# Kernel tuning notes

Hardware: AMD Instinct MI355X
Metric: run time of the kernel (lower is better)

Reference implementation:

```python
"""Hybrid diffusion / flow-matching backbone: DEPTH interleaved layers over latent tokens with an un-noised context prefix.

Layer i uses token mixer (i mod 2): 0 = multi-head latent attention (low-rank KV, decoupled 2-D axial rotary key),
1 = multi-scale centred pooling mixer (PoolFormer style). Every layer is followed by a PEER product-key expert FFN.
Each sub-layer: h = x*(1+scale)+shift (adaLN from SiLU(c) or SiLU(c_ctx)), x <- LayerNorm(alpha*x + gate*sublayer(h)).

Inputs:  x (BATCH, SEQ, D_MODEL), c (BATCH, D_MODEL), ctx (BATCH, CTX_LEN, D_MODEL), c_ctx (D_MODEL,), plus weights.
Output:  latent stream (BATCH, SEQ, D_MODEL).
"""
import jax, jax.numpy as jnp
from jax import lax

D_MODEL = 1024
BATCH = 2
SEQ = 8192
DEPTH = 4

GRID_W = 64
CTX_LEN = 256
N_MIXERS = 2
N_MLA_LAYERS = (DEPTH + N_MIXERS - 1) // N_MIXERS
N_POOL_LAYERS = DEPTH // N_MIXERS
MLA_HEADS = 8
QK_NOPE_DIM = 128
QK_ROPE_DIM = 64
V_HEAD_DIM = 128
Q_LORA_RANK = 384
KV_LORA_RANK = 256
MLA_IN_DIM = Q_LORA_RANK + KV_LORA_RANK + QK_ROPE_DIM
ROPE_THETA = 10000.0
Q_BLOCK = 128
POOL_WINDOWS = (2, 4, 8, 16)
N_POOL_GROUPS = 4
POOL_GROUP_DIM = D_MODEL // N_POOL_GROUPS
PEER_HEADS = 8
PEER_N_KEYS = 128
PEER_N_EXPERTS = PEER_N_KEYS * PEER_N_KEYS
PEER_QUERY_DIM = 256
PEER_HALF = PEER_QUERY_DIM // 2
PEER_TOPK = 16
PEER_BLOCK = 128
LN_EPS = 1e-5
RMS_EPS = 1e-6
DEEPNORM_ALPHA = (2.0 * DEPTH) ** 0.25
DEEPNORM_BETA = (8.0 * DEPTH) ** -0.25
N_MOD = 6


def _layernorm(x, g, b):
    xf = x.astype(jnp.float32)
    mu = jnp.mean(xf, axis=-1, keepdims=True)
    var = jnp.mean(jnp.square(xf - mu), axis=-1, keepdims=True)
    return ((xf - mu) * lax.rsqrt(var + LN_EPS) * g + b).astype(x.dtype)


def _rmsnorm(x, g):
    xf = x.astype(jnp.float32)
    return (xf * lax.rsqrt(jnp.mean(jnp.square(xf), axis=-1, keepdims=True) + RMS_EPS) * g).astype(x.dtype)


def _axial_rope_tables(n_tokens):
    rows_n = n_tokens // GRID_W
    row = jnp.repeat(jnp.arange(rows_n), GRID_W).astype(jnp.float32)
    col = jnp.tile(jnp.arange(GRID_W), rows_n).astype(jnp.float32)
    n_freq = QK_ROPE_DIM // 4
    freqs = ROPE_THETA ** (-jnp.arange(n_freq, dtype=jnp.float32) / n_freq)
    ang = jnp.concatenate([row[:, None] * freqs, col[:, None] * freqs], axis=-1)
    return jnp.cos(ang), jnp.sin(ang)


def _apply_rope(x, cos, sin):
    half = x.shape[-1] // 2
    xf = x.astype(jnp.float32)
    x1, x2 = xf[..., :half], xf[..., half:]
    return jnp.concatenate([x1 * cos - x2 * sin, x1 * sin + x2 * cos], axis=-1).astype(x.dtype)


def _block_attention(q, k, v):
    b, s, h, dk = q.shape
    scale = dk ** -0.5
    qb = q.reshape(b, s // Q_BLOCK, Q_BLOCK, h, dk).transpose(1, 0, 2, 3, 4)

    def one(qblk):
        sc = jnp.einsum('bqhd,bkhd->bhqk', qblk, k, preferred_element_type=jnp.float32) * scale
        p = jax.nn.softmax(sc, axis=-1).astype(v.dtype)
        return jnp.einsum('bhqk,bkhd->bqhd', p, v)

    o = lax.map(one, qb)
    return o.transpose(1, 0, 2, 3, 4).reshape(b, s, h * v.shape[-1])


def _mla_qkv(h, rope, w_in, q_norm_g, kv_norm_g, w_uq, w_ukv, with_queries):
    b, l, _ = h.shape
    z = h @ w_in
    c_q = z[..., :Q_LORA_RANK]
    c_kv = z[..., Q_LORA_RANK:Q_LORA_RANK + KV_LORA_RANK]
    k_rope = z[..., Q_LORA_RANK + KV_LORA_RANK:]
    kv = (_rmsnorm(c_kv, kv_norm_g) @ w_ukv).reshape(b, l, MLA_HEADS, QK_NOPE_DIM + V_HEAD_DIM)
    k_nope, v = kv[..., :QK_NOPE_DIM], kv[..., QK_NOPE_DIM:]
    if rope is not None:
        cos, sin = rope
        k_rope = _apply_rope(k_rope, cos, sin)
    k = jnp.concatenate([k_nope, jnp.broadcast_to(k_rope[:, :, None, :], (b, l, MLA_HEADS, QK_ROPE_DIM))], axis=-1)
    if not with_queries:
        return None, k, v
    q = (_rmsnorm(c_q, q_norm_g) @ w_uq).reshape(b, l, MLA_HEADS, QK_NOPE_DIM + QK_ROPE_DIM)
    q_nope, q_rope = q[..., :QK_NOPE_DIM], q[..., QK_NOPE_DIM:]
    if rope is not None:
        q_rope = _apply_rope(q_rope, cos[:, None, :], sin[:, None, :])
    return jnp.concatenate([q_nope, q_rope], axis=-1), k, v


def _centred_mean_minus_self(x, window):
    b, l, ch = x.shape
    xf = x.astype(jnp.float32)
    cs = jnp.concatenate([jnp.zeros((b, 1, ch), jnp.float32), jnp.cumsum(xf, axis=1)], axis=1)
    t = jnp.arange(l)
    lo = jnp.clip(t - window // 2, 0, l)
    hi = jnp.clip(t + window // 2, 0, l)
    tot = jnp.take(cs, hi, axis=1) - jnp.take(cs, lo, axis=1)
    cnt = (hi - lo).astype(jnp.float32)[None, :, None]
    return (tot / cnt - xf).astype(x.dtype)


def _pool_mixer(h, w_in, w_grp, scale, w_out):
    b, l, _ = h.shape
    zg = (h @ w_in).reshape(b, l, N_POOL_GROUPS, POOL_GROUP_DIM)
    pooled = jnp.stack([_centred_mean_minus_self(zg[:, :, g], POOL_WINDOWS[g]) for g in range(N_POOL_GROUPS)], axis=2)
    y = jnp.einsum('blgc,gcd->blgd', pooled, w_grp).reshape(b, l, D_MODEL) * scale
    return y @ w_out


def _peer(h, w_q, k1, k2, u_tab, v_tab):
    b, l, d = h.shape
    q = (h @ w_q).reshape(b, l, PEER_HEADS, 2, PEER_HALF)
    s1 = jnp.einsum('blhc,hnc->blhn', q[..., 0, :], k1, preferred_element_type=jnp.float32)
    s2 = jnp.einsum('blhc,hnc->blhn', q[..., 1, :], k2, preferred_element_type=jnp.float32)
    v1, i1 = lax.top_k(s1, PEER_TOPK)
    v2, i2 = lax.top_k(s2, PEER_TOPK)
    cand_s = (v1[..., :, None] + v2[..., None, :]).reshape(b, l, PEER_HEADS, PEER_TOPK * PEER_TOPK)
    cand_i = (i1[..., :, None] * PEER_N_KEYS + i2[..., None, :]).reshape(b, l, PEER_HEADS, PEER_TOPK * PEER_TOPK)
    top_s, pos = lax.top_k(cand_s, PEER_TOPK)
    idx = jnp.take_along_axis(cand_i, pos, axis=-1)
    g = jax.nn.softmax(top_s, axis=-1).astype(h.dtype)
    n_blk = (b * l) // PEER_BLOCK
    n_sel = PEER_HEADS * PEER_TOPK
    hb = h.reshape(n_blk, PEER_BLOCK, d)
    ib = idx.reshape(n_blk, PEER_BLOCK, n_sel)
    gb = g.reshape(n_blk, PEER_BLOCK, n_sel)

    def one(args):
        hx, ix, gx = args
        u = jnp.take(u_tab, ix, axis=0)
        a = jax.nn.gelu(jnp.einsum('ted,td->te', u, hx), approximate=False)
        vv = jnp.take(v_tab, ix, axis=0)
        return jnp.einsum('te,ted->td', gx * a, vv)

    return lax.map(one, (hb, ib, gb)).reshape(b, l, d)


def _post_norm(x, y, gate, g, b):
    return _layernorm(DEEPNORM_ALPHA * x + gate * y, g, b)


def setup_inputs(seed: int = 0) -> dict:
    key = jax.random.key(seed)
    ks = jax.random.split(key, 24)
    nrm = lambda k, shp, s: jax.random.normal(k, shp, jnp.float32) * s
    D = D_MODEL
    return {
        "x": nrm(ks[0], (BATCH, SEQ, D), 1.0),
        "c": nrm(ks[1], (BATCH, D), 1.0),
        "ctx": nrm(ks[2], (BATCH, CTX_LEN, D), 1.0),
        "c_ctx": nrm(ks[3], (D,), 1.0),
        "w_mod": nrm(ks[4], (DEPTH, D, N_MOD * D), 0.5 * D ** -0.5),
        "b_mod": nrm(ks[5], (DEPTH, N_MOD * D), 0.02),
        "ln_g": 1.0 + nrm(ks[6], (DEPTH, 2, D), 0.05),
        "ln_b": nrm(ks[7], (DEPTH, 2, D), 0.02),
        "mla_w_in": nrm(ks[8], (N_MLA_LAYERS, D, MLA_IN_DIM), D ** -0.5),
        "mla_q_norm": 1.0 + nrm(ks[9], (N_MLA_LAYERS, Q_LORA_RANK), 0.05),
        "mla_kv_norm": 1.0 + nrm(ks[10], (N_MLA_LAYERS, KV_LORA_RANK), 0.05),
        "mla_w_uq": nrm(ks[11], (N_MLA_LAYERS, Q_LORA_RANK, MLA_HEADS * (QK_NOPE_DIM + QK_ROPE_DIM)), Q_LORA_RANK ** -0.5),
        "mla_w_ukv": nrm(ks[12], (N_MLA_LAYERS, KV_LORA_RANK, MLA_HEADS * (QK_NOPE_DIM + V_HEAD_DIM)), KV_LORA_RANK ** -0.5),
        "mla_w_o": nrm(ks[13], (N_MLA_LAYERS, MLA_HEADS * V_HEAD_DIM, D), DEEPNORM_BETA * (MLA_HEADS * V_HEAD_DIM) ** -0.5),
        "pool_w_in": nrm(ks[14], (N_POOL_LAYERS, D, D), D ** -0.5),
        "pool_w_grp": nrm(ks[15], (N_POOL_LAYERS, N_POOL_GROUPS, POOL_GROUP_DIM, POOL_GROUP_DIM), POOL_GROUP_DIM ** -0.5),
        "pool_scale": 1.0 + nrm(ks[16], (N_POOL_LAYERS, D), 0.1),
        "pool_w_out": nrm(ks[17], (N_POOL_LAYERS, D, D), DEEPNORM_BETA * D ** -0.5),
        "peer_w_q": nrm(ks[18], (DEPTH, D, PEER_HEADS * PEER_QUERY_DIM), D ** -0.5),
        "peer_k1": nrm(ks[19], (DEPTH, PEER_HEADS, PEER_N_KEYS, PEER_HALF), PEER_HALF ** -0.5),
        "peer_k2": nrm(ks[20], (DEPTH, PEER_HEADS, PEER_N_KEYS, PEER_HALF), PEER_HALF ** -0.5),
        "peer_u": nrm(ks[21], (DEPTH, PEER_N_EXPERTS, D), D ** -0.5),
        "peer_v": nrm(ks[22], (DEPTH, PEER_N_EXPERTS, D), DEEPNORM_BETA),
    }


def reference(x, c, ctx, c_ctx, w_mod, b_mod, ln_g, ln_b, mla_w_in, mla_q_norm, mla_kv_norm, mla_w_uq, mla_w_ukv, mla_w_o,
              pool_w_in, pool_w_grp, pool_scale, pool_w_out, peer_w_q, peer_k1, peer_k2, peer_u, peer_v):
    b, s, _ = x.shape
    rope = _axial_rope_tables(s)
    silu_c = jax.nn.silu(c)
    silu_ctx = jax.nn.silu(c_ctx)
    for i in range(DEPTH):
        mixer = i % N_MIXERS
        j = i // N_MIXERS
        ctx_needed = any(k % N_MIXERS == 0 for k in range(i + 1, DEPTH))
        ml = (silu_c @ w_mod[i] + b_mod[i])[:, None, :]
        mc = silu_ctx @ w_mod[i] + b_mod[i]
        sh1, sc1, g1, sh2, sc2, g2 = jnp.split(ml, N_MOD, axis=-1)
        csh1, csc1, cg1, csh2, csc2, cg2 = jnp.split(mc, N_MOD, axis=-1)
        hx = x * (1.0 + sc1) + sh1
        hc = ctx * (1.0 + csc1) + csh1
        if mixer == 0:
            w = (mla_w_in[j], mla_q_norm[j], mla_kv_norm[j], mla_w_uq[j], mla_w_ukv[j])
            q, k, v = _mla_qkv(hx, rope, *w, True)
            qc, kc, vc = _mla_qkv(hc, None, *w, ctx_needed)
            y = _block_attention(q, jnp.concatenate([k, kc], axis=1), jnp.concatenate([v, vc], axis=1)) @ mla_w_o[j]
            if ctx_needed:
                yc = _block_attention(qc, kc, vc) @ mla_w_o[j]
        else:
            w = (pool_w_in[j], pool_w_grp[j], pool_scale[j], pool_w_out[j])
            y = _pool_mixer(hx, *w)
            if ctx_needed:
                yc = _pool_mixer(hc, *w)
        pw = (peer_w_q[i], peer_k1[i], peer_k2[i], peer_u[i], peer_v[i])
        x = _post_norm(x, y, g1, ln_g[i, 0], ln_b[i, 0])
        x = _post_norm(x, _peer(x * (1.0 + sc2) + sh2, *pw), g2, ln_g[i, 1], ln_b[i, 1])
        if ctx_needed:
            ctx = _post_norm(ctx, yc, cg1, ln_g[i, 0], ln_b[i, 0])
            ctx = _post_norm(ctx, _peer(ctx * (1.0 + csc2) + csh2, *pw), cg2, ln_g[i, 1], ln_b[i, 1])
    return x
```

## Files before the change

kernel.hip:

```cpp
#include <hip/hip_runtime.h>
#include <hip/hip_cooperative_groups.h>
#include <cstdio>
#include <cstdint>
#include <cstring>
namespace cg = cooperative_groups;

#ifndef MK_ONE_LAUNCH
#define MK_ONE_LAUNCH 1
#endif

#ifndef PROBE_PH
#define PROBE_PH -1
#endif
#ifndef PROBE_N
#define PROBE_N 0
#endif
#ifndef PROBE_MODE
#define PROBE_MODE 0
#endif
#define DEV __device__ __forceinline__
#define PHASE __device__ __forceinline__
typedef _Float16 hf;
typedef _Float16 h2v __attribute__((ext_vector_type(2)));
typedef _Float16 h4v __attribute__((ext_vector_type(4)));
// ... 815 lines not shown
      for (int ks = 0; ks < 8; ++ks) bq[ks] = *(const h8v*)(qp + ks * 16);
#pragma unroll
      for (int ks = 0; ks < 8; ++ks) {
#pragma unroll
        for (int m = 0; m < 4; ++m) {
          const int row = m * 32 + r32;
          const h8v ak = *(const h8v*)(Klds + half * 32768 + row * 256 + (((ks * 2 + hi) ^ (row & 15)) << 4));
          acc[m] = __builtin_amdgcn_mfma_f32_32x32x16_f16(ak, bq[ks], acc[m], 0, 0, 0);
        }
      }
      if (half == 0) local_top16(acc, hi, A1); else local_top16(acc, hi, A2);
    }
    unsigned L[16];
    {
      unsigned Bq[16];
#pragma unroll
      for (int i = 0; i < 16; ++i) { auto rr = __builtin_amdgcn_permlane32_swap(A1[i], A2[i], false, false); L[i] = rr[0]; Bq[i] = rr[1]; }
      merge_top16(L, Bq);
    }
    float f1[16], f2[16];
    {
      unsigned pk1 = 0, pk2 = 0, w1[4], w2[4];
#pragma unroll
      for (int i = 0; i < 16; ++i) {
        auto rr = __builtin_amdgcn_permlane32_swap(L[i], L[i], false, false);
        const unsigned k1 = rr[0], k2 = rr[1];
        f1[i] = unpack_val(k1, 0x7Fu); f2[i] = unpack_val(k2, 0x7Fu);
        pk1 |= (k1 & 0x7Fu) << (8 * (i & 3)); pk2 |= (k2 & 0x7Fu) << (8 * (i & 3));
        if ((i & 3) == 3) { w1[i >> 2] = pk1; w2[i >> 2] = pk2; pk1 = 0; pk2 = 0; }
      }
      *(u4v*)(lut) = (u4v){w1[0], w1[1], w1[2], w1[3]}; *(u4v*)(lut + 16) = (u4v){w2[0], w2[1], w2[2], w2[3]};
    }
    unsigned c[64];
    {
      int n = 0;
#pragma unroll
      for (int a = 0; a < 16; ++a)
#pragma unroll
        for (int b = 0; b < 16; ++b) if ((a + 1) * (b + 1) <= 16) { c[n] = pack_key(f1[a] + f2[b], (unsigned)(a * 16 + b), 0xFFu); ++n; }
#pragma unroll
      for (int i = 50; i < 64; ++i) c[i] = 0u;
    }
    unsigned T[16];
    {
      unsigned t[16];
#pragma unroll
      for (int grp = 0; grp < 4; ++grp) {
#pragma unroll
        for (int r = 0; r < 16; ++r) t[r] = c[grp * 16 + r];
        bitonic_sort_desc<16>(t);
        if (grp == 0) {
#pragma unroll
          for (int r = 0; r < 16; ++r) T[r] = t[r];
        } else merge_top16(T, t);
      }
    }
    float sv[16]; const float mx = unpack_val(T[0], 0xFFu); float den = 0.f;
#pragma unroll
    for (int i = 0; i < 16; ++i) { sv[i] = __expf(unpack_val(T[i], 0xFFu) - mx); den += sv[i]; }
    const float rden = 1.f / den;
    asm volatile("s_waitcnt lgkmcnt(0)" ::: "memory");
    if (hi == 0) {
      unsigned short* ip = IDX + (size_t)token * 128 + h * 16; float* gp = G + (size_t)token * 128 + h * 16;
#pragma unroll
      for (int i = 0; i < 16; ++i) {
        const unsigned id = T[i] & 0xFFu; const int a = id >> 4, b = id & 15;
        const int i1 = lut[a], i2 = lut[16 + b];
        ip[i] = (unsigned short)(i1 * 128 + i2); gp[i] = sv[i] * rden;
      }
    }
  }
}

DEV float gelu_exact(float x) { return 0.5f * x * (1.f + erff(x * 0.7071067811865476f)); }

struct XRole { int lx, nlx, rank, cnt; };
constexpr int CTL_WORDS = 8;
#define LAS3 __attribute__((address_space(3)))
DEV XRole get_role(PP p, char* lds, int bid, int nblk, bool one_launch) {
  XRole r;
  if (!one_launch) { r.lx = bid & 7; r.nlx = 8; r.rank = bid >> 3; r.cnt = (nblk + 7 - (bid & 7)) >> 3; return r; }
  volatile LAS3 unsigned* st = (volatile LAS3 unsigned*)(lds + LDS_TOTAL);
  if (__builtin_amdgcn_workitem_id_x() == 0 && st[7] == 0u) {
    unsigned* bar = (unsigned*)(p->ws + OFF_BAR); const unsigned x = st[3];
    unsigned lx = 0, nlx = 0, cnt = 1;
    for (unsigned j = 0; j < 16; ++j) { const unsigned c = __hip_atomic_load(&bar[256 + 64 * j], __ATOMIC_RELAXED, __HIP_MEMORY_SCOPE_AGENT); if (c > 0u) { if (j < x) ++lx; ++nlx; } if (j == x) cnt = c > 0u ? c : 1u; }
    st[4] = lx; st[5] = nlx > 0u ? nlx : 1u; st[6] = cnt; st[7] = 1u;
  }
  __syncthreads();
  r.lx = __builtin_amdgcn_readfirstlane((int)st[4]); r.nlx = __builtin_amdgcn_readfirstlane((int)st[5]); r.cnt = __builtin_amdgcn_readfirstlane((int)st[6]); r.rank = __builtin_amdgcn_readfirstlane((int)st[2]);
  return r;
}
DEV void fp8x16_to_f32(u4v d, float (&o)[16]) {
#pragma unroll
  for (int q = 0; q < 4; ++q) { const f2v lo = __builtin_amdgcn_cvt_pk_f32_fp8((int)d[q], false), hi = __builtin_amdgcn_cvt_pk_f32_fp8((int)d[q], true); o[4 * q] = lo[0]; o[4 * q + 1] = lo[1]; o[4 * q + 2] = hi[0]; o[4 * q + 3] = hi[1]; }
}
DEV void* uniform_ptr(const void* q) { const unsigned long long b = (unsigned long long)q; const unsigned lo = __builtin_amdgcn_readfirstlane((unsigned)b), hi = __builtin_amdgcn_readfirstlane((unsigned)(b >> 32)); return (void*)(((unsigned long long)hi << 32) | lo); }
template <int CTRL> DEV float dpp_mov(float v) { return __builtin_bit_cast(float, __builtin_amdgcn_update_dpp(0, __builtin_bit_cast(int, v), CTRL, 0xF, 0xF, true)); }
PHASE void peer_u_phase(PP p, int layer, int M, const XRole r, int bid, int nblk) {
  const int tid = get_tid(), wid = tid >> 6, lane = tid & 63, g = lane >> 3, c = lane & 7;
  const hf* H = (const hf*)(p->ws + OFF_H); const unsigned short* IDX = (const unsigned short*)(p->ws + OFF_IDX);
  const int t0 = r.rank * 8 + wid, step = r.cnt * 8;
  const int slot_out = g * 16 + ((c & 4) ? 8 : 0) + ((c & 1) ? 4 : 0) + ((c & 2) ? 2 : 0);
  for (int s = r.lx; s < 8; s += r.nlx) {
    const __amdgpu_buffer_rsrc_t rs = __builtin_amdgcn_make_buffer_rsrc(uniform_ptr(p->ws + OFF_U8 + ((size_t)(layer * 8 + s) * NEXP) * 128), 0, NEXP * 128, 0x00020000);
    hf* PDs = (hf*)(p->ws + OFF_PD) + (size_t)s * MALL * 128 + slot_out;
    const hf* Hs = H + s * 128 + c * 16;
    int eA[16]; u4v dA[16], dB[16]; h8v hA0, hA1, hB0, hB1;
#define U_LOADE(E, tok) do { const u4v* ip_ = (const u4v*)(IDX + (size_t)(tok) * 128 + g * 16); _Pragma("unroll") for (int q = 0; q < 2; ++q) { const u4v t_ = ip_[q]; _Pragma("unroll") for (int k = 0; k < 4; ++k) { E[8 * q + 2 * k] = (int)(t_[k] & 0xFFFFu); E[8 * q + 2 * k + 1] = (int)(t_[k] >> 16); } } } while (0)
#define U_ISSUE(D, E, H0, H1, tok) do { _Pragma("unroll") for (int i = 0; i < 16; ++i) D[i] = __builtin_amdgcn_raw_buffer_load_b128(rs, E[i] * 128 + c * 16, 0, 0); \
    H0 = *(const h8v*)(Hs + (size_t)(tok) * 1024); H1 = *(const h8v*)(Hs + (size_t)(tok) * 1024 + 8); } while (0)
#define U_COMPUTE(D, H0, H1, tok) do { const h2v* hp0_ = (const h2v*)&H0; const h2v* hp1_ = (const h2v*)&H1; float pd[16];                        \
    _Pragma("unroll") for (int i = 0; i < 16; ++i) { float a = 0.f;                                                                                  \
      _Pragma("unroll") for (int q = 0; q < 4; ++q) { const int dw = (int)D[i][q];                                                                   \
        a = __builtin_amdgcn_fdot2(__builtin_amdgcn_cvt_scalef32_pk_f16_fp8(dw, 1.0f, false), q < 2 ? hp0_[2 * q] : hp1_[2 * q - 4], a, false);     \
        a = __builtin_amdgcn_fdot2(__builtin_amdgcn_cvt_scalef32_pk_f16_fp8(dw, 1.0f, true), q < 2 ? hp0_[2 * q + 1] : hp1_[2 * q - 3], a, false); } \
      pd[i] = a; }                                                                                                                                    \
    float r8[8], r4[4], r2[2];                                                                                                                        \
    _Pragma("unroll") for (int k = 0; k < 8; ++k) { const float keep = (c & 4) ? pd[8 + k] : pd[k], send = (c & 4) ? pd[k] : pd[8 + k]; r8[k] = keep + dpp_mov<0x141>(send); } \
    _Pragma("unroll") for (int k = 0; k < 4; ++k) { const float keep = (c & 1) ? r8[4 + k] : r8[k], send = (c & 1) ? r8[k] : r8[4 + k]; r4[k] = keep + dpp_mov<0xB1>(send); }  \
    _Pragma("unroll") for (int k = 0; k < 2; ++k) { const float keep = (c & 2) ? r4[2 + k] : r4[k], send = (c & 2) ? r4[k] : r4[2 + k]; r2[k] = keep + dpp_mov<0x4E>(send); }  \
    h2v pdo_; pdo_[0] = (hf)(r2[0] * 0.0625f); pdo_[1] = (hf)(r2[1] * 0.0625f); *(h2v*)(PDs + (size_t)(tok) * 128) = pdo_; } while (0)
    if (t0 < M) { U_LOADE(eA, t0); U_ISSUE(dA, eA, hA0, hA1, t0); }
    if (t0 + step < M) U_LOADE(eA, t0 + step);
    for (int token = t0; token < M; token += 2 * step) {
      if (token + step < M) U_ISSUE(dB, eA, hB0, hB1, token + step);
      if (token + 2 * step < M) U_LOADE(eA, token + 2 * step);
      U_COMPUTE(dA, hA0, hA1, token);
      if (token + step >= M) break;
      if (token + 2 * step < M) U_ISSUE(dA, eA, hA0, hA1, token + 2 * step);
      if (token + 3 * step < M) U_LOADE(eA, token + 3 * step);
      U_COMPUTE(dB, hB0, hB1, token + step);
    }
#undef U_LOADE
#undef U_ISSUE
#undef U_COMPUTE
  }
}
PHASE void peer_w_phase(PP p, int layer, int M, int bid, int nblk) {
  const hf* PD = (const hf*)(p->ws + OFF_PD); const unsigned short* IDX = (const unsigned short*)(p->ws + OFF_IDX); const float* G = (const float*)(p->ws + OFF_G);
  const float* SU = (const float*)(p->ws + OFF_SU) + (size_t)layer * NEXP; const float* SV = (const float*)(p->ws + OFF_SV) + (size_t)layer * NEXP;
  hf* W = (hf*)(p->ws + OFF_W);
  const long total = (long)M * 128 / 8;
  for (long i8 = (long)bid * NTHR + get_tid(); i8 < total; i8 += (long)nblk * NTHR) {
    const long i = i8 * 8;
    float s[8] = {0, 0, 0, 0, 0, 0, 0, 0};
#pragma unroll
    for (int k = 0; k < 8; ++k) { const h8v v = *(const h8v*)(PD + (size_t)k * MALL * 128 + i);
#pragma unroll
      for (int j = 0; j < 8; ++j) s[j] += (float)v[j]; }
    const u4v ev = *(const u4v*)(IDX + i); const f4v g0 = *(const f4v*)(G + i), g1 = *(const f4v*)(G + i + 4);
    h8v w;
#pragma unroll
    for (int j = 0; j < 8; ++j) { const int e = (int)((ev[j >> 1] >> (16 * (j & 1))) & 0xFFFFu); const float g = j < 4 ? g0[j & 3] : g1[j & 3]; w[j] = (hf)(g * gelu_exact(SU[e] * 16.f * s[j]) * SV[e]); }
    *(h8v*)(W + i) = w;
  }
}
PHASE void peer_v_phase(PP p, int layer, int M, const XRole r, int bid, int nblk) {
  const int tid = get_tid(), wid = tid >> 6, lane = tid & 63, g = lane >> 3, c = lane & 7;
  const unsigned short* IDX = (const unsigned short*)(p->ws + OFF_IDX); const hf* W = (const hf*)(p->ws + OFF_W);
  const int t0 = r.rank * 8 + wid, step = r.cnt * 8;
  for (int s = r.lx; s < 8; s += r.nlx) {
    const __amdgpu_buffer_rsrc_t rs = __builtin_amdgcn_make_buffer_rsrc(uniform_ptr(p->ws + OFF_V8 + ((size_t)(layer * 8 + s) * NEXP) * 128), 0, NEXP * 128, 0x00020000);
    hf* OUTs = (hf*)(p->ws + OFF_Y) + s * 128 + c * 16 + 2 * g;
    int eA[16]; u4v dA[16], dB[16]; float wA[16], wB[16];
#define V_LOADE(E, tok) do { const u4v* ip_ = (const u4v*)(IDX + (size_t)(tok) * 128 + g * 16); _Pragma("unroll") for (int q = 0; q < 2; ++q) { const u4v t_ = ip_[q]; _Pragma("unroll") for (int k = 0; k < 4; ++k) { E[8 * q + 2 * k] = (int)(t_[k] & 0xFFFFu); E[8 * q + 2 * k + 1] = (int)(t_[k] >> 16); } } } while (0)
#define V_ISSUE(D, E, WW, tok) do { _Pragma("unroll") for (int i = 0; i < 16; ++i) D[i] = __builtin_amdgcn_raw_buffer_load_b128(rs, E[i] * 128 + c * 16, 0, 0); \
    const h8v* wp_ = (const h8v*)(W + (size_t)(tok) * 128 + g * 16); _Pragma("unroll") for (int q = 0; q < 2; ++q) { const h8v u_ = wp_[q]; _Pragma("unroll") for (int k = 0; k < 8; ++k) WW[8 * q + k] = (float)u_[k]; } } while (0)
#define V_COMPUTE(D, WW, tok) do { float acc[16];                                                                                                   \
    _Pragma("unroll") for (int j = 0; j < 16; ++j) acc[j] = 0.f;                                                                                     \
    _Pragma("unroll") for (int i = 0; i < 16; ++i) { float vf[16]; fp8x16_to_f32(D[i], vf);                                                          \
      _Pragma("unroll") for (int j = 0; j < 16; ++j) acc[j] = fmaf(WW[i], vf[j], acc[j]); }                                                          \
    float r8[8], r4[4], r2[2];                                                                                                                        \
    _Pragma("unroll") for (int k = 0; k < 8; ++k) { auto rr = __builtin_amdgcn_permlane32_swap(__float_as_uint(acc[k]), __float_as_uint(acc[8 + k]), false, false); r8[k] = __uint_as_float(rr[0]) + __uint_as_float(rr[1]); } \
    _Pragma("unroll") for (int k = 0; k < 4; ++k) { auto rr = __builtin_amdgcn_permlane16_swap(__float_as_uint(r8[k]), __float_as_uint(r8[4 + k]), false, false); r4[k] = __uint_as_float(rr[0]) + __uint_as_float(rr[1]); }   \
    _Pragma("unroll") for (int k = 0; k < 2; ++k) { const float keep = (g & 1) ? r4[2 + k] : r4[k], send = (g & 1) ? r4[k] : r4[2 + k]; r2[k] = keep + dpp_mov<0x128>(send); }                                                    \
    h2v o_; o_[0] = (hf)r2[0]; o_[1] = (hf)r2[1]; *(h2v*)(OUTs + (size_t)(tok) * 1024) = o_; } while (0)
    if (t0 < M) { V_LOADE(eA, t0); V_ISSUE(dA, eA, wA, t0); }
    if (t0 + step < M) V_LOADE(eA, t0 + step);
    for (int token = t0; token < M; token += 2 * step) {
      if (token + step < M) V_ISSUE(dB, eA, wB, token + step);
      if (token + 2 * step < M) V_LOADE(eA, token + 2 * step);
      V_COMPUTE(dA, wA, token);
      if (token + step >= M) break;
      if (token + 2 * step < M) V_ISSUE(dA, eA, wA, token + 2 * step);
      if (token + 3 * step < M) V_LOADE(eA, token + 3 * step);
      V_COMPUTE(dB, wB, token + step);
    }
#undef V_LOADE
#undef V_ISSUE
#undef V_COMPUTE
  }
}

DEV void transpose_tile(const TJob j, int tile, char* lds) {
  float* T = (float*)lds;
  const int tid = get_tid();
  const int ntn = j.Npad / 64, kt = tile / ntn, nt = tile - kt * ntn, k0 = kt * 64, n0 = nt * 64;
#pragma unroll
  for (int jj = 0; jj < 2; ++jj) {
    const int kl = (tid >> 4) + 32 * jj, nl = (tid & 15) * 4;
    f4v v = {0.f, 0.f, 0.f, 0.f};
    if (n0 + nl < j.N) v = *(const f4v*)(j.src + (size_t)(k0 + kl) * j.N + n0 + nl);
    const float gsc = j.gs ? j.gs[k0 + kl] : 1.f;
#pragma unroll
    for (int i = 0; i < 4; ++i) T[(nl + i) * 65 + kl] = v[i] * gsc;
  }
  __syncthreads();
  { const int nl = tid >> 3, kc = (tid & 7) * 8; h8v o;
#pragma unroll
    for (int i = 0; i < 8; ++i) o[i] = (hf)T[nl * 65 + kc + i];
    *(h8v*)(j.dst + (size_t)(n0 + nl) * j.K + k0 + kc) = o; }
  __syncthreads();
}
DEV void convert_f16(const float* __restrict__ src, hf* __restrict__ dst, long n8, int bid, int nblk) {
  for (long i = (long)bid * NTHR + get_tid(); i < n8; i += (long)nblk * NTHR) {
    const f4v a = *(const f4v*)(src + i * 8), b = *(const f4v*)(src + i * 8 + 4);
    h8v o = {(hf)a[0], (hf)a[1], (hf)a[2], (hf)a[3], (hf)b[0], (hf)b[1], (hf)b[2], (hf)b[3]};
    *(h8v*)(dst + i * 8) = o;
  }
}
PHASE void prologue_a(PP p, char* lds, int bid, int nblk) {
  const int tid = get_tid(), wid = tid >> 6, lane = tid & 63;
  {
    float* sin_ = (float*)lds;
    float* red = (float*)lds + 3072;
    for (int i = tid; i < 3072; i += NTHR) { const int v = i >> 10, k = i & 1023; const float x = v < 2 ? p->in[I_C][v * 1024 + k] : p->in[I_CCTX][k]; sin_[i] = silu(x); }
    __syncthreads();
    float* MOD = (float*)(p->ws + OFF_MOD);
    for (int it = bid; it < 4 * 96; it += nblk) {
      const int l = it / 96, cg = it - l * 96, col = cg * 64 + lane;
      const float* w = p->in[I_WMOD] + ((size_t)l * 1024 + wid * 128) * 6144 + col;
      float a0 = 0.f, a1 = 0.f, a2 = 0.f;
#pragma unroll 8
      for (int k = 0; k < 128; ++k) { const float wv = w[(size_t)k * 6144]; const int kk = wid * 128 + k; a0 += sin_[kk] * wv; a1 += sin_[1024 + kk] * wv; a2 += sin_[2048 + kk] * wv; }
      red[(wid * 3 + 0) * 64 + lane] = a0; red[(wid * 3 + 1) * 64 + lane] = a1; red[(wid * 3 + 2) * 64 + lane] = a2;
      __syncthreads();
      if (tid < 192) { const int v = tid >> 6, c = tid & 63; float s = p->in[I_BMOD][(size_t)l * 6144 + cg * 64 + c];
#pragma unroll
        for (int w8 = 0; w8 < 8; ++w8) s += red[(w8 * 3 + v) * 64 + c];
        MOD[((size_t)(l * 3 + v)) * 6144 + cg * 64 + c] = s; }
      __syncthreads();
    }
  }
  for (int it = bid; it < p->ntiles; it += nblk) {
    int jn = 0;
    for (int q = 1; q < p->njobs; ++q) if (it >= p->jobs[q].tile0) jn = q;
    TJob jb; jb.src = p->jobs[jn].src; jb.dst = p->jobs[jn].dst; jb.gs = p->jobs[jn].gs; jb.K = p->jobs[jn].K; jb.N = p->jobs[jn].N; jb.Npad = p->jobs[jn].Npad; jb.tile0 = p->jobs[jn].tile0;
    transpose_tile(jb, it - jb.tile0, lds);
  }
  convert_f16(p->in[I_EK1], (hf*)(p->ws + OFF_K1), (long)4 * 8 * 128 * 128 / 8, bid, nblk);
  convert_f16(p->in[I_EK2], (hf*)(p->ws + OFF_K2), (long)4 * 8 * 128 * 128 / 8, bid, nblk);
  for (int tb = 0; tb < 2; ++tb) {
    const float* src = p->in[tb ? I_EV : I_EU]; unsigned char* dst = (unsigned char*)(p->ws + (tb ? OFF_V8 : OFF_U8)); float* scl = (float*)(p->ws + (tb ? OFF_SV : OFF_SU));
    for (int row0 = (bid * 8 + wid) * 4; row0 < 4 * NEXP; row0 += nblk * 8 * 4) {
      f4v a[4][4];
#pragma unroll
      for (int rr = 0; rr < 4; ++rr)
#pragma unroll
        for (int k = 0; k < 4; ++k) a[rr][k] = __builtin_nontemporal_load((const f4v*)(src + (size_t)(row0 + rr) * 1024 + lane * 4 + k * 256));
#pragma unroll
      for (int rr = 0; rr < 4; ++rr) {
        const int row = row0 + rr; float mx = 0.f;
#pragma unroll
        for (int k = 0; k < 4; ++k) mx = fmaxf(mx, fmaxf(fmaxf(fabsf(a[rr][k][0]), fabsf(a[rr][k][1])), fmaxf(fabsf(a[rr][k][2]), fabsf(a[rr][k][3]))));
#pragma unroll
        for (int o = 32; o > 0; o >>= 1) mx = fmaxf(mx, __shfl_xor(mx, o));
        const float sc = fmaxf(mx, 1e-30f) * (1.f / 448.f), inv = 1.f / sc;
        const int layer = row >> 14, e = row & (NEXP - 1);
#pragma unroll
        for (int k = 0; k < 4; ++k) {
          int w = __builtin_amdgcn_cvt_pk_fp8_f32(a[rr][k][0] * inv, a[rr][k][1] * inv, 0, false); w = __builtin_amdgcn_cvt_pk_fp8_f32(a[rr][k][2] * inv, a[rr][k][3] * inv, w, true);
          const int col = k * 256 + lane * 4;
          *(int*)(dst + ((size_t)(layer * 8 + (col >> 7)) * NEXP + e) * 128 + (col & 127)) = w;
        }
        if (lane == 0) scl[row] = sc;
      }
    }
  }
  {
    float* cosT = (float*)(p->ws + OFF_ROPE); float* sinT = cosT + 8192 * 32;
    for (int i = bid * NTHR + tid; i < 8192 * 32; i += nblk * NTHR) {
      const int s = i >> 5, j = i & 31; const float fr = powf(10000.f, -(float)(j & 15) / 16.f);
      const float pos = (float)(j < 16 ? (s >> 6) : (s & 63)); const float ang = pos * fr;
      cosT[i] = cosf(ang); sinT[i] = sinf(ang);
    }
  }
}
PHASE void prologue_b(PP p, int bid, int nblk) {
  hf* X = (hf*)(p->ws + OFF_X); hf* H = (hf*)(p->ws + OFF_H);
  const long total = (long)MALL * 128, stride = (long)nblk * NTHR;
  for (long idx0 = (long)bid * NTHR + get_tid(); idx0 < total; idx0 += 4 * stride) {
    f4v a[4], b[4];
#pragma unroll
    for (int k = 0; k < 4; ++k) { const long idx = idx0 + k * stride; const long ii = idx < total ? idx : idx0; const int row = (int)(ii >> 7), c0 = (int)(ii & 127) * 8;
      const float* src = row < NTOK ? p->in[I_X] + (size_t)row * 1024 : p->in[I_CTX] + (size_t)(row - NTOK) * 1024;
      a[k] = *(const f4v*)(src + c0); b[k] = *(const f4v*)(src + c0 + 4); }
#pragma unroll
    for (int k = 0; k < 4; ++k) { const long idx = idx0 + k * stride; if (idx >= total) break; const int row = (int)(idx >> 7), c0 = (int)(idx & 127) * 8;
      { h8v xv = {(hf)a[k][0], (hf)a[k][1], (hf)a[k][2], (hf)a[k][3], (hf)b[k][0], (hf)b[k][1], (hf)b[k][2], (hf)b[k][3]}; *(h8v*)(X + (size_t)row * 1024 + c0) = xv; }
      const float* sh = modp(p, 0, row, 0); const float* sc = modp(p, 0, row, 1);
      h8v o;
#pragma unroll
      for (int i = 0; i < 4; ++i) { o[i] = (hf)(a[k][i] * (1.f + sc[c0 + i]) + sh[c0 + i]); o[4 + i] = (hf)(b[k][i] * (1.f + sc[c0 + 4 + i]) + sh[c0 + 4 + i]); }
      *(h8v*)(H + (size_t)row * 1024 + c0) = o; }
  }
}

constexpr int NSUB = 11;
constexpr int NPHASE = 2 + NSUB * DEPTH;
DEV void run_phase(PP p, int ph, char* lds, int bid, int nblk, bool dry, bool one_launch) {
  if (ph == 0) { prologue_a(p, lds, bid, nblk); return; }
  if (ph == 1) { prologue_b(p, bid, nblk); return; }
  const int layer = (ph - 2) / NSUB, sub = (ph - 2) - layer * NSUB, j = layer >> 1;
  const int M = layer < 2 ? MALL : NTOK;
  char* ws = p->ws;
  const float* cosT = (const float*)(ws + OFF_ROPE); const float* sinT = cosT + 8192 * 32;
  if (sub >= 4) {
    if (sub == 4) ln_phase(p, layer, 0, M, bid, nblk, dry);
    else if (sub == 5) { EpiStore e{(hf*)(ws + OFF_PQ), 2048, nullptr};
      gemm_phase<EpiStore>((const hf*)(ws + OFF_H), 1024, (const hf*)(ws + OFF_PEERWQ) + (size_t)layer * 2048 * 1024, 1024, M, 2048, 1024, 0, e, lds, bid, nblk, dry); }
    else if (sub == 6) topk_phase(p, layer, M, lds, bid, nblk);
    else if (sub == 7) peer_u_phase(p, layer, M, get_role(p, lds, bid, nblk, one_launch), bid, nblk);
    else if (sub == 8) peer_w_phase(p, layer, M, bid, nblk);
    else if (sub == 9) peer_v_phase(p, layer, M, get_role(p, lds, bid, nblk, one_launch), bid, nblk);
    else ln_phase(p, layer, 1, M, bid, nblk, dry);
    return;
  }
  if ((layer & 1) == 0) {
    if (sub == 0) { EpiZ e{(hf*)(ws + OFF_Z), (hf*)(ws + OFF_KR), cosT, sinT, (float*)(ws + OFF_RSSP)};
      gemm_phase<EpiZ>((const hf*)(ws + OFF_H), 1024, (const hf*)(ws + OFF_WIN) + (size_t)j * 768 * 1024, 1024, MALL, 768, 1024, 0, e, lds, bid, nblk, dry); }
    else if (sub == 1) {
      { EpiQ e{(hf*)(ws + OFF_Q), (hf*)(ws + OFF_QC), cosT, sinT, (const float*)(ws + OFF_RSSP)};
        gemm_phase<EpiQ>((const hf*)(ws + OFF_Z), 768, (const hf*)(ws + OFF_WUQ) + (size_t)j * 1536 * 384, 384, NTOK, 1536, 384, 0, e, lds, bid, nblk, dry, NTOK, M); }
      { EpiKV e{(hf*)(ws + OFF_K), (long)((OFF_V - OFF_K) / 2), (const float*)(ws + OFF_RSSP)};
        gemm_phase<EpiKV>((const hf*)(ws + OFF_Z) + 384, 768, (const hf*)(ws + OFF_WUKV) + (size_t)j * 2048 * 256, 256, NTOK, 2048, 256, 0, e, lds, bid, nblk, dry, NTOK, MALL); }
    }
    else if (sub == 2) attn_phase(p, layer == 0, lds, bid, nblk, dry);
    else { EpiStore e{(hf*)(ws + OFF_Y), 1024, nullptr};
      gemm_phase<EpiStore>((const hf*)(ws + OFF_ATT), 1024, (const hf*)(ws + OFF_WO) + (size_t)j * 1024 * 1024, 1024, NTOK, 1024, 1024, 0, e, lds, bid, nblk, dry, NTOK, M); }
  } else {
    if (sub == 0) { EpiStore e{(hf*)(ws + OFF_Z), 1024, nullptr};
      gemm_phase<EpiStore>((const hf*)(ws + OFF_H), 1024, (const hf*)(ws + OFF_PWIN) + (size_t)j * 1024 * 1024, 1024, NTOK, 1024, 1024, 0, e, lds, bid, nblk, dry, NTOK, M); }
    else if (sub == 1) pool_phase(p, M, bid, nblk);
    else if (sub == 2) { EpiStore e{(hf*)(ws + OFF_PQ), 1024, p->in[I_PSCALE] + (size_t)j * 1024};
      gemm_phase<EpiStore>((const hf*)(ws + OFF_ATT), 1024, (const hf*)(ws + OFF_PGRP) + (size_t)j * 1024 * 256, 256, NTOK, 1024, 256, 256, e, lds, bid, nblk, dry, NTOK, M); }
    else { EpiStore e{(hf*)(ws + OFF_Y), 1024, nullptr};
      gemm_phase<EpiStore>((const hf*)(ws + OFF_PQ), 1024, (const hf*)(ws + OFF_PWOUT) + (size_t)j * 1024 * 1024, 1024, NTOK, 1024, 1024, 0, e, lds, bid, nblk, dry, NTOK, M); }
  }
}


#define XB_TMO      128
#define XB_XCNT(j)  (256  + 64 * (j))
#define XB_XSUB(j)  (1280 + 64 * (j))
#define XB_XGEN(j)  (2304 + 64 * (j))
#define XB_TOP      3328
#define XB_TOPGEN   3392
#define XB_RANK(j)  (3456 + 32 * (j))
#define XCD_BAR_WORDS 4096
#define XB_SPIN_CAP (1u << 22)
#define LAS __attribute__((address_space(3)))
DEV unsigned xb_ld(unsigned* p)              { return __hip_atomic_load(p, __ATOMIC_RELAXED, __HIP_MEMORY_SCOPE_AGENT); }
DEV unsigned xb_add(unsigned* p, unsigned v) { return __hip_atomic_fetch_add(p, v, __ATOMIC_RELAXED, __HIP_MEMORY_SCOPE_AGENT); }
DEV unsigned xb_xcc_id() { return (unsigned)__builtin_amdgcn_s_getreg((3 << 11) | 20) & 0xFu; }
#define XB_SPIN(cond, bar) do { unsigned _sp = 0; while (cond) { __builtin_amdgcn_s_sleep(1); \
    if ((++_sp & 255u) == 0u) { if (xb_ld(&(bar)[XB_TMO])) break; if (_sp > XB_SPIN_CAP) { atomicAdd(&(bar)[XB_TMO], 1u); break; } } } } while (0)
struct XcdBarrier { unsigned* bar; unsigned x; volatile LAS unsigned* st; };
DEV XcdBarrier xcd_barrier_post(unsigned* bar, volatile LAS unsigned* st) {
  XcdBarrier b; b.bar = bar; b.x = xb_xcc_id(); b.st = st;
  if (__builtin_amdgcn_workitem_id_x() == 0) (void)xb_add(&bar[XB_XCNT(b.x)], 1u);
  return b;
}
DEV void xcd_barrier_complete(unsigned* bar, unsigned x, unsigned& nloc, unsigned& nx) {
  const unsigned G = gridDim.x * gridDim.y * gridDim.z;
  unsigned sum, cnt, mine, sp = 0u;
  for (;;) {
    sum = 0u; cnt = 0u; mine = 0u;
#pragma unroll
    for (unsigned j = 0; j < 16; ++j) { const unsigned c = xb_ld(&bar[XB_XCNT(j)]); sum += c; cnt += (c > 0u) ? 1u : 0u; mine = (j == x) ? c : mine; }
    if (sum == G) break;
    __builtin_amdgcn_s_sleep(1);
    if ((++sp & 255u) == 0u) { if (xb_ld(&bar[XB_TMO])) break; if (sp > XB_SPIN_CAP) { atomicAdd(&bar[XB_TMO], 1u); break; } }
  }
  nloc = mine > 0u ? mine : 1u; nx = cnt > 0u ? cnt : 1u;
}
DEV void xcd_barrier(const XcdBarrier& b) {
  asm volatile("s_waitcnt vmcnt(0)" ::: "memory");
  __syncthreads();
  if (__builtin_amdgcn_workitem_id_x() == 0) {
    unsigned* bar = b.bar;
    __builtin_amdgcn_s_waitcnt(0);
    unsigned nloc = b.st[0], nx = b.st[1];
    if (nloc == 0u) { xcd_barrier_complete(bar, b.x, nloc, nx); b.st[0] = nloc; b.st[1] = nx; }
    const unsigned old = xb_add(&bar[XB_XSUB(b.x)], 1u);
    const unsigned gen = old / nloc;
    if (old + 1u == (gen + 1u) * nloc) {
      __builtin_amdgcn_fence(__ATOMIC_RELEASE, "agent");
      asm volatile("s_waitcnt vmcnt(0)" ::: "memory");
      const unsigned og = xb_add(&bar[XB_TOP], 1u);
      const unsigned tg = og / nx;
      if (og + 1u == (tg + 1u) * nx) xb_add(&bar[XB_TOPGEN], 1u);
// ... 75 lines not shown
```

Baseline: 4.684 ms.

## Accumulate PEER value mix in packed fp16 and batch prologue transposes and loads

Result: no change. 4.604 ms (-1.7%).

```diff
diff --git a/kernel.hip b/kernel.hip
--- a/kernel.hip
+++ b/kernel.hip
@@ -991,7 +991,7 @@
     const u4v ev = *(const u4v*)(IDX + i); const f4v g0 = *(const f4v*)(G + i), g1 = *(const f4v*)(G + i + 4);
     h8v w;
 #pragma unroll
-    for (int j = 0; j < 8; ++j) { const int e = (int)((ev[j >> 1] >> (16 * (j & 1))) & 0xFFFFu); const float g = j < 4 ? g0[j & 3] : g1[j & 3]; w[j] = (hf)(g * gelu_exact(SU[e] * 16.f * s[j]) * SV[e]); }
+    for (int j = 0; j < 8; ++j) { const int e = (int)((ev[j >> 1] >> (16 * (j & 1))) & 0xFFFFu); const float g = j < 4 ? g0[j & 3] : g1[j & 3]; w[j] = (hf)(g * gelu_exact(SU[e] * 16.f * s[j]) * SV[e] * 256.f); }
     *(h8v*)(W + i) = w;
   }
 }
@@ -1006,10 +1006,14 @@
 #define V_LOADE(E, tok) do { const u4v* ip_ = (const u4v*)(IDX + (size_t)(tok) * 128 + g * 16); _Pragma("unroll") for (int q = 0; q < 2; ++q) { const u4v t_ = ip_[q]; _Pragma("unroll") for (int k = 0; k < 4; ++k) { E[8 * q + 2 * k] = (int)(t_[k] & 0xFFFFu); E[8 * q + 2 * k + 1] = (int)(t_[k] >> 16); } } } while (0)
 #define V_ISSUE(D, E, WW, tok) do { _Pragma("unroll") for (int i = 0; i < 16; ++i) D[i] = __builtin_amdgcn_raw_buffer_load_b128(rs, E[i] * 128 + c * 16, 0, 0); \
     const h8v* wp_ = (const h8v*)(W + (size_t)(tok) * 128 + g * 16); _Pragma("unroll") for (int q = 0; q < 2; ++q) { const h8v u_ = wp_[q]; _Pragma("unroll") for (int k = 0; k < 8; ++k) WW[8 * q + k] = (float)u_[k]; } } while (0)
-#define V_COMPUTE(D, WW, tok) do { float acc[16];                                                                                                   \
-    _Pragma("unroll") for (int j = 0; j < 16; ++j) acc[j] = 0.f;                                                                                     \
-    _Pragma("unroll") for (int i = 0; i < 16; ++i) { float vf[16]; fp8x16_to_f32(D[i], vf);                                                          \
-      _Pragma("unroll") for (int j = 0; j < 16; ++j) acc[j] = fmaf(WW[i], vf[j], acc[j]); }                                                          \
+#define V_COMPUTE(D, WW, tok) do { h2v ah[8];                                                                                                      \
+    _Pragma("unroll") for (int j = 0; j < 8; ++j) { ah[j][0] = (hf)0.f; ah[j][1] = (hf)0.f; }                                                         \
+    _Pragma("unroll") for (int i = 0; i < 16; ++i) { h2v w2_; w2_[0] = (hf)WW[i]; w2_[1] = w2_[0];                                                    \
+      _Pragma("unroll") for (int q = 0; q < 4; ++q) { const int dw_ = (int)D[i][q];                                                                   \
+        { const auto c_ = __builtin_amdgcn_cvt_scalef32_pk_f16_fp8(dw_, 1.0f, false); ah[2 * q] = __builtin_elementwise_fma(w2_, *(const h2v*)&c_, ah[2 * q]); }                            \
+        { const auto c_ = __builtin_amdgcn_cvt_scalef32_pk_f16_fp8(dw_, 1.0f, true); ah[2 * q + 1] = __builtin_elementwise_fma(w2_, *(const h2v*)&c_, ah[2 * q + 1]); } } }                  \
+    float acc[16];                                                                                                                                    \
+    _Pragma("unroll") for (int j = 0; j < 8; ++j) { acc[2 * j] = (float)ah[j][0] * (1.f / 256.f); acc[2 * j + 1] = (float)ah[j][1] * (1.f / 256.f); } \
     float r8[8], r4[4], r2[2];                                                                                                                        \
     _Pragma("unroll") for (int k = 0; k < 8; ++k) { auto rr = __builtin_amdgcn_permlane32_swap(__float_as_uint(acc[k]), __float_as_uint(acc[8 + k]), false, false); r8[k] = __uint_as_float(rr[0]) + __uint_as_float(rr[1]); } \
     _Pragma("unroll") for (int k = 0; k < 4; ++k) { auto rr = __builtin_amdgcn_permlane16_swap(__float_as_uint(r8[k]), __float_as_uint(r8[4 + k]), false, false); r4[k] = __uint_as_float(rr[0]) + __uint_as_float(rr[1]); }   \
@@ -1032,24 +1036,43 @@
   }
 }
 
-DEV void transpose_tile(const TJob j, int tile, char* lds) {
+DEV void transpose_tiles(const TJob j, int tile0, int ntl, char* lds) {
   float* T = (float*)lds;
   const int tid = get_tid();
-  const int ntn = j.Npad / 64, kt = tile / ntn, nt = tile - kt * ntn, k0 = kt * 64, n0 = nt * 64;
-#pragma unroll
-  for (int jj = 0; jj < 2; ++jj) {
-    const int kl = (tid >> 4) + 32 * jj, nl = (tid & 15) * 4;
-    f4v v = {0.f, 0.f, 0.f, 0.f};
-    if (n0 + nl < j.N) v = *(const f4v*)(j.src + (size_t)(k0 + kl) * j.N + n0 + nl);
-    const float gsc = j.gs ? j.gs[k0 + kl] : 1.f;
-#pragma unroll
-    for (int i = 0; i < 4; ++i) T[(nl + i) * 65 + kl] = v[i] * gsc;
+  const int ntn = j.Npad / 64;
+  f4v v[4][2];
+#pragma unroll
+  for (int q = 0; q < 4; ++q) {
+    const int tile = tile0 + (q < ntl ? q : 0), kt = tile / ntn, nt = tile - kt * ntn, k0 = kt * 64, n0 = nt * 64;
+#pragma unroll
+    for (int jj = 0; jj < 2; ++jj) {
+      const int kl = (tid >> 4) + 32 * jj, nl = (tid & 15) * 4;
+      v[q][jj] = (f4v){0.f, 0.f, 0.f, 0.f};
+      if (q < ntl && n0 + nl < j.N) v[q][jj] = *(const f4v*)(j.src + (size_t)(k0 + kl) * j.N + n0 + nl);
+    }
+  }
+#pragma unroll
+  for (int q = 0; q < 4; ++q) {
+    const int tile = tile0 + (q < ntl ? q : 0), kt = tile / ntn, k0 = kt * 64;
+#pragma unroll
+    for (int jj = 0; jj < 2; ++jj) {
+      const int kl = (tid >> 4) + 32 * jj, nl = (tid & 15) * 4;
+      const float gsc = j.gs ? j.gs[k0 + kl] : 1.f;
+#pragma unroll
+      for (int i = 0; i < 4; ++i) T[q * 4160 + (nl + i) * 65 + kl] = v[q][jj][i] * gsc;
+    }
   }
   __syncthreads();
-  { const int nl = tid >> 3, kc = (tid & 7) * 8; h8v o;
-#pragma unroll
-    for (int i = 0; i < 8; ++i) o[i] = (hf)T[nl * 65 + kc + i];
-    *(h8v*)(j.dst + (size_t)(n0 + nl) * j.K + k0 + kc) = o; }
+#pragma unroll
+  for (int q = 0; q < 4; ++q) {
+    if (q < ntl) {
+      const int tile = tile0 + q, kt = tile / ntn, nt = tile - kt * ntn, k0 = kt * 64, n0 = nt * 64;
+      const int nl = tid >> 3, kc = (tid & 7) * 8; h8v o;
+#pragma unroll
+      for (int i = 0; i < 8; ++i) o[i] = (hf)T[q * 4160 + nl * 65 + kc + i];
+      *(h8v*)(j.dst + (size_t)(n0 + nl) * j.K + k0 + kc) = o;
+    }
+  }
   __syncthreads();
 }
 DEV void convert_f16(const float* __restrict__ src, hf* __restrict__ dst, long n8, int bid, int nblk) {
@@ -1071,8 +1094,13 @@
       const int l = it / 96, cg = it - l * 96, col = cg * 64 + lane;
       const float* w = p->in[I_WMOD] + ((size_t)l * 1024 + wid * 128) * 6144 + col;
       float a0 = 0.f, a1 = 0.f, a2 = 0.f;
-#pragma unroll 8
-      for (int k = 0; k < 128; ++k) { const float wv = w[(size_t)k * 6144]; const int kk = wid * 128 + k; a0 += sin_[kk] * wv; a1 += sin_[1024 + kk] * wv; a2 += sin_[2048 + kk] * wv; }
+      for (int k0 = 0; k0 < 128; k0 += 32) {
+        float wv[32];
+#pragma unroll
+        for (int k = 0; k < 32; ++k) wv[k] = __builtin_nontemporal_load(w + (size_t)(k0 + k) * 6144);
+#pragma unroll
+        for (int k = 0; k < 32; ++k) { const int kk = wid * 128 + k0 + k; a0 += sin_[kk] * wv[k]; a1 += sin_[1024 + kk] * wv[k]; a2 += sin_[2048 + kk] * wv[k]; }
+      }
       red[(wid * 3 + 0) * 64 + lane] = a0; red[(wid * 3 + 1) * 64 + lane] = a1; red[(wid * 3 + 2) * 64 + lane] = a2;
       __syncthreads();
       if (tid < 192) { const int v = tid >> 6, c = tid & 63; float s = p->in[I_BMOD][(size_t)l * 6144 + cg * 64 + c];
@@ -1082,11 +1110,13 @@
       __syncthreads();
     }
   }
-  for (int it = bid; it < p->ntiles; it += nblk) {
+  for (int it = bid * 4; it < p->ntiles; it += nblk * 4) {
     int jn = 0;
     for (int q = 1; q < p->njobs; ++q) if (it >= p->jobs[q].tile0) jn = q;
     TJob jb; jb.src = p->jobs[jn].src; jb.dst = p->jobs[jn].dst; jb.gs = p->jobs[jn].gs; jb.K = p->jobs[jn].K; jb.N = p->jobs[jn].N; jb.Npad = p->jobs[jn].Npad; jb.tile0 = p->jobs[jn].tile0;
-    transpose_tile(jb, it - jb.tile0, lds);
+    const int jend = jn + 1 < p->njobs ? p->jobs[jn + 1].tile0 : p->ntiles;
+    const int ntl = jend - it < 4 ? jend - it : 4;
+    transpose_tiles(jb, it - jb.tile0, ntl, lds);
   }
   convert_f16(p->in[I_EK1], (hf*)(p->ws + OFF_K1), (long)4 * 8 * 128 * 128 / 8, bid, nblk);
   convert_f16(p->in[I_EK2], (hf*)(p->ws + OFF_K2), (long)4 * 8 * 128 * 128 / 8, bid, nblk);
```
